# Kernel tuning notes

Hardware: AMD Instinct MI355X
Metric: run time of the kernel (lower is better)

The kernel has to match this reference:

```python
"""Hybrid decoder block with parallel gated token mixers and adaLN conditioning.

Inputs: x (BATCH, SEQ, D_MODEL) float32 residual stream, c (BATCH, D_MODEL) float32
per-sequence conditioning vector, plus per-layer parameters stacked on a leading
DEPTH axis. Output: (BATCH, SEQ, D_MODEL).

Per layer:
  mod = Linear(silu(c)) -> shift1, scale1, gate1, shift2, scale2, gate2
  h   = RMSNorm(x) * (1 + scale1) + shift1
  [u_ssm | cB | cC | cx | g_ssm | g_conv] = h @ W_in   (single combined input projection)
  y_ssm  = GLU(Re(C state) + D u)   with S5 MIMO complex-diagonal state per 16-channel group
  y_conv = cB * causal_depthwise_conv3(cC * cx)
  m = sigmoid(g_ssm) * (y_ssm @ P_ssm) + sigmoid(g_conv) * (y_conv @ P_conv)
  x = x + gate1 * (m @ W_out)
  x = x + gate2 * SquaredReLU-MLP(RMSNorm(x) * (1 + scale2) + shift2)
Final RMSNorm.
"""
import math
import jax, jax.numpy as jnp
from jax import lax

D_MODEL = 1024
BATCH = 32
SEQ = 2048
DEPTH = 1

D_SSM = D_MODEL // 2
SSM_GROUP = 16
N_SSM_GROUPS = D_SSM // SSM_GROUP
SSM_STATE = 64
D_CONV = D_MODEL // 2
CONV_WIDTH = 3
D_FF = 4 * D_MODEL
N_BRANCH = 2
N_MOD = 6
RMS_EPS = 1e-6
DT_MIN = 1e-3
DT_MAX = 1e-1
IN_COLS = D_SSM + 3 * D_CONV + N_BRANCH * D_MODEL


def rmsnorm(x, g):
    xf = x.astype(jnp.float32)
    y = xf * lax.rsqrt(jnp.mean(xf * xf, axis=-1, keepdims=True) + RMS_EPS)
    return (y * g.astype(jnp.float32)).astype(x.dtype)


def modulate(h, shift, scale):
    return h * (1 + scale[:, None, :]) + shift[:, None, :]


def s5_mimo(u, lam_re, lam_im, log_dt, b_re, b_im, c_re, c_im, d_skip):
    """u (B,L,G,H) -> (B,L,G,H). Per group g: complex diagonal state of size P,
    zero-order-hold discretisation, causal linear recurrence via associative scan."""
    f32 = jnp.float32
    n_len = u.shape[1]
    u32 = u.astype(f32)
    lam = lax.complex(lam_re.astype(f32), lam_im.astype(f32))
    dt = jnp.exp(log_dt.astype(f32))[:, None]
    lam_bar = jnp.exp(lam * dt)
    b = lax.complex(b_re.astype(f32), b_im.astype(f32))
    b_bar = ((lam_bar - 1) / lam)[..., None] * b
    bu = jnp.einsum('blgh,gph->blgp', u32.astype(jnp.complex64), b_bar)
    a = jnp.broadcast_to(lam_bar[None, None], (1, n_len) + lam_bar.shape)

    def combine(e1, e2):
        a1, s1 = e1
        a2, s2 = e2
        return a1 * a2, a2 * s1 + s2

    _, states = lax.associative_scan(combine, (a, bu), axis=1)
    c = lax.complex(c_re.astype(f32), c_im.astype(f32))
    y = jnp.real(jnp.einsum('blgp,ghp->blgh', states, c))
    y = y + d_skip.astype(f32) * u32
    return y.astype(u.dtype)


def short_gated_conv(cx, cb, cc, conv_w):
    """y = B * conv_w3(C * x), depthwise causal width-3 conv over positions. (B,L,Dc)"""
    v = cc * cx
    w = conv_w.astype(v.dtype)[:, None, :]
    y = lax.conv_general_dilated(
        v, w, window_strides=(1,), padding=[(CONV_WIDTH - 1, 0)],
        dimension_numbers=('NWC', 'WIO', 'NWC'), feature_group_count=D_CONV)
    return cb * y


def setup_inputs(seed: int = 0) -> dict:
    key = jax.random.key(seed)
    ks = jax.random.split(key, 24)
    f32 = jnp.float32
    G, H, P = N_SSM_GROUPS, SSM_GROUP, SSM_STATE

    def nrm(k, shape, scale):
        return jax.random.normal(k, shape, f32) * scale

    x = jax.random.normal(ks[0], (BATCH, SEQ, D_MODEL), f32)
    c = jax.random.normal(ks[1], (BATCH, D_MODEL), f32)
    norm1_g = 1.0 + nrm(ks[2], (DEPTH, D_MODEL), 0.02)
    norm2_g = 1.0 + nrm(ks[3], (DEPTH, D_MODEL), 0.02)
    w_ada = nrm(ks[4], (DEPTH, D_MODEL, N_MOD * D_MODEL), 0.5 * D_MODEL ** -0.5)
    b_ada = nrm(ks[5], (DEPTH, N_MOD * D_MODEL), 0.01)
    w_in = nrm(ks[6], (DEPTH, D_MODEL, IN_COLS), D_MODEL ** -0.5)
    lam_re = -0.5 + nrm(ks[7], (DEPTH, G, P), 0.02)
    lam_im = math.pi * jnp.arange(P, dtype=f32)[None, None, :] + nrm(ks[8], (DEPTH, G, P), 0.02)
    log_dt = jax.random.uniform(ks[9], (DEPTH, G), f32, math.log(DT_MIN), math.log(DT_MAX))
    b_re = nrm(ks[10], (DEPTH, G, P, H), (2 * H) ** -0.5)
    b_im = nrm(ks[11], (DEPTH, G, P, H), (2 * H) ** -0.5)
    c_re = nrm(ks[12], (DEPTH, G, H, P), P ** -0.5)
    c_im = nrm(ks[13], (DEPTH, G, H, P), P ** -0.5)
    d_skip = nrm(ks[14], (DEPTH, D_SSM), 1.0)
    w_glu = nrm(ks[15], (DEPTH, D_SSM, D_SSM), D_SSM ** -0.5)
    b_glu = nrm(ks[16], (DEPTH, D_SSM), 0.01)
    conv_w = nrm(ks[17], (DEPTH, CONV_WIDTH, D_CONV), CONV_WIDTH ** -0.5)
    w_proj_ssm = nrm(ks[18], (DEPTH, D_SSM, D_MODEL), D_SSM ** -0.5)
    w_proj_conv = nrm(ks[19], (DEPTH, D_CONV, D_MODEL), D_CONV ** -0.5)
    w_out = nrm(ks[20], (DEPTH, D_MODEL, D_MODEL), D_MODEL ** -0.5)
    w_ff1 = nrm(ks[21], (DEPTH, D_MODEL, D_FF), D_MODEL ** -0.5)
    w_ff2 = nrm(ks[22], (DEPTH, D_FF, D_MODEL), D_FF ** -0.5)
    final_g = 1.0 + nrm(ks[23], (D_MODEL,), 0.02)
    return {"x": x, "c": c, "norm1_g": norm1_g, "norm2_g": norm2_g,
            "w_ada": w_ada, "b_ada": b_ada, "w_in": w_in,
            "lam_re": lam_re, "lam_im": lam_im, "log_dt": log_dt,
            "b_re": b_re, "b_im": b_im, "c_re": c_re, "c_im": c_im,
            "d_skip": d_skip, "w_glu": w_glu, "b_glu": b_glu, "conv_w": conv_w,
            "w_proj_ssm": w_proj_ssm, "w_proj_conv": w_proj_conv, "w_out": w_out,
            "w_ff1": w_ff1, "w_ff2": w_ff2, "final_g": final_g}


def reference(x, c, norm1_g, norm2_g, w_ada, b_ada, w_in, lam_re, lam_im, log_dt,
              b_re, b_im, c_re, c_im, d_skip, w_glu, b_glu, conv_w,
              w_proj_ssm, w_proj_conv, w_out, w_ff1, w_ff2, final_g):
    n_b, n_len, _ = x.shape
    split_at = [D_SSM, D_SSM + D_CONV, D_SSM + 2 * D_CONV, D_SSM + 3 * D_CONV,
                D_SSM + 3 * D_CONV + D_MODEL]
    c_act = jax.nn.silu(c)
    for l in range(DEPTH):
        mod = c_act @ w_ada[l] + b_ada[l]
        sh1, sc1, g1, sh2, sc2, g2 = jnp.split(mod, N_MOD, axis=-1)

        h = modulate(rmsnorm(x, norm1_g[l]), sh1, sc1)
        p = h @ w_in[l]
        u_s, cb, cc, cx, gate_s, gate_c = jnp.split(p, split_at, axis=-1)

        u_g = u_s.reshape(n_b, n_len, N_SSM_GROUPS, SSM_GROUP)
        y_s = s5_mimo(u_g, lam_re[l], lam_im[l], log_dt[l], b_re[l], b_im[l],
                      c_re[l], c_im[l], d_skip[l].reshape(N_SSM_GROUPS, SSM_GROUP))
        y_s = jax.nn.gelu(y_s.reshape(n_b, n_len, D_SSM))
        y_s = y_s * jax.nn.sigmoid(y_s @ w_glu[l] + b_glu[l])

        y_c = short_gated_conv(cx, cb, cc, conv_w[l])

        merged = (jax.nn.sigmoid(gate_s) * (y_s @ w_proj_ssm[l])
                  + jax.nn.sigmoid(gate_c) * (y_c @ w_proj_conv[l]))
        x = x + g1[:, None, :] * (merged @ w_out[l])

        h2 = modulate(rmsnorm(x, norm2_g[l]), sh2, sc2)
        f = jnp.square(jax.nn.relu(h2 @ w_ff1[l])) @ w_ff2[l]
        x = x + g2[:, None, :] * f
    return rmsnorm(x, final_g)
```

## Files before the change

kernel.hip:

```cpp
#include <hip/hip_runtime.h>
#include <cstdio>
#include <cstdint>

#define LAS __attribute__((address_space(3)))
#define GAS __attribute__((address_space(1)))
typedef unsigned short bf16_t;
typedef short bf16x8 __attribute__((ext_vector_type(8)));
typedef float f32x4 __attribute__((ext_vector_type(4)));
typedef float f32x2 __attribute__((ext_vector_type(2)));
typedef unsigned u32x4 __attribute__((ext_vector_type(4)));
typedef unsigned u32x2 __attribute__((ext_vector_type(2)));

#ifndef MK_N_LAUNCHES
#define MK_N_LAUNCHES 1
#endif
#ifndef PH_MASK
#define PH_MASK 0xFFFF
#endif

constexpr int D = 1024, BATCH = 32, SEQ = 2048, M = BATCH * SEQ, NPANEL = M / 256;
constexpr int DS = 512, DC = 512, DFF = 4096, INC = 4096, NMOD = 6;
constexpr int NG = 32, NH = 16, NP = 64, CT = 16, NCH = SEQ / CT;
constexpr float RMS_EPS = 1e-6f;

constexpr size_t MiB = 1u << 20;
constexpr size_t WS_CTL = 0, CTL_ZERO_BYTES = 1 * MiB;
constexpr size_t WS_MOD = 1 * MiB;
constexpr size_t WS_WIN = 2 * MiB;
constexpr size_t WS_WGLU = 10 * MiB;
constexpr size_t WS_PSSM = 11 * MiB;
constexpr size_t WS_PCONV = 12 * MiB;
constexpr size_t WS_WOUT = 13 * MiB;
constexpr size_t WS_W1 = 15 * MiB;
constexpr size_t WS_W2 = 23 * MiB;
constexpr size_t WS_BT1 = 31 * MiB;
constexpr size_t WS_BT2 = 33 * MiB;
constexpr size_t WS_L16 = 41 * MiB;
constexpr size_t WS_HN = 48 * MiB;
constexpr size_t WS_U = 176 * MiB;
constexpr size_t WS_CB = 240 * MiB;
constexpr size_t WS_V = 304 * MiB;
constexpr size_t WS_YG = 368 * MiB;
constexpr size_t WS_PANEL = 432 * MiB;
constexpr size_t PANEL_BYTES = 2 * MiB, PL_GS = 0, PL_GC = 512 * 1024, PL_MG = 1024 * 1024, PL_YS = 1536 * 1024, PL_YC = 1792 * 1024;
constexpr size_t WS_END = 944 * MiB;
constexpr int CW_TMO = 0, CW_BAR = 4096;

constexpr int RING_BYTES = 131072;
constexpr int MISC_OFF = 143360;
constexpr int LDS_BYTES = 147456;
constexpr int SSM_SOFF = 65536;
constexpr int NWAVES = 8;

#define RLX_AGENT __ATOMIC_RELAXED, __HIP_MEMORY_SCOPE_AGENT
#define LDS_WAIT() asm volatile("s_waitcnt lgkmcnt(0)" ::: "memory")
#define VM_WAIT() asm volatile("s_waitcnt vmcnt(0)" ::: "memory")

__device__ __forceinline__ unsigned f2bf(float f) { unsigned u = __builtin_bit_cast(unsigned, f); return (u + 0x7fffu + ((u >> 16) & 1u)) >> 16; }
__device__ __forceinline__ unsigned pk2(float lo, float hi) { return f2bf(lo) | (f2bf(hi) << 16); }
__device__ __forceinline__ unsigned cvt_pk_bf16(float lo, float hi) { unsigned r; asm volatile("v_cvt_pk_bf16_f32 %0, %1, %2" : "=v"(r) : "v"(lo), "v"(hi)); return r; }
__device__ __forceinline__ float bf_lo(unsigned w) { return __uint_as_float(w << 16); }
__device__ __forceinline__ float bf_hi(unsigned w) { return __uint_as_float(w & 0xffff0000u); }
__device__ __forceinline__ float fsigmoid(float v) { return __builtin_amdgcn_rcpf(1.0f + __expf(-v)); }
__device__ __forceinline__ float gelu_tanh(float v) { const float u = 0.7978845608028654f * (v + 0.044715f * v * v * v); return v * __builtin_amdgcn_rcpf(1.0f + __expf(-2.0f * u)); }
__device__ __forceinline__ float wave_sum(float v) {
#pragma unroll
    for (int o = 1; o < 64; o <<= 1) v += __shfl_xor(v, o);
    return v;
}

namespace pg8 {
constexpr int BM = 256, BK = 64, HALF = 128, HTB = HALF * BK * 2, STAGE_BYTES = 8 * HTB;
__device__ __forceinline__ int lds_byte(int r, int c) { const int st = (r >> 4) * 2 + (c >> 5), rr = r & 15, cc = c & 31, ob = rr * 64 + cc * 2; return st * 1024 + (ob ^ (((ob >> 9) & 1) << 5)); }
__device__ __forceinline__ void stage_rc(int b, int& R, int& C) { const int st = b / 1024, sb = b % 1024, swz = sb ^ (((sb >> 9) & 1) << 5); R = (st >> 1) * 16 + swz / 64; C = (st & 1) * 32 + (swz % 64) / 2; }
__device__ __forceinline__ int perm32(int rho) { const int n = rho >> 4, i = rho & 15; return 8 * (i >> 2) + 4 * n + (i & 3); }

struct UnitD { const char* A; const char* B; int pn; int part; };

template <class Epi, class Sched, bool ALIGN_EPI, bool SP2>
__device__ __forceinline__ void gemm_phase(LAS unsigned char* lds, const int K, const Sched& S, const Epi& E) {
    int tid_ = threadIdx.x; asm volatile("" : "+v"(tid_));
    const int tid = tid_, wid = __builtin_amdgcn_readfirstlane(tid >> 6), lane = tid & 63, wr = wid >> 2, wc = wid & 3, fr = lane & 15, fq = lane >> 4;
    const int nt = K / BK;
    unsigned voffA[2], voffB[2];
#pragma unroll
    for (int i = 0; i < 2; ++i) { int R, C; stage_rc(tid * 16 + i * 8192, R, C); const int Rb = Epi::PERM ? ((R & ~31) + perm32(R & 31)) : R;
        voffA[i] = (unsigned)(R * K + C) * 2u; voffB[i] = (unsigned)(Rb * K + C) * 2u; }
    const size_t kstep = (size_t)(BK * 2);
    const size_t hstep = (size_t)HALF * K * 2;
    const unsigned ldsw = (unsigned)wid * 1024u;
    const int aoff = lds_byte(wr * 64 + fr, fq * 8), boff = lds_byte(wc * 32 + fr, fq * 8);
#define PG8_SA(b, h) (((b) * 2 + (h)) * HTB)
#define PG8_SB(b, h) ((4 + (b) * 2 + (h)) * HTB)
#define PG8_STAGE(bufoff, gbase, voff) do { _Pragma("unroll") for (int _i = 0; _i < 2; ++_i) \
        __builtin_amdgcn_global_load_lds((const unsigned*)((const char*)(gbase) + (voff)[_i]), (LAS unsigned*)(lds + (bufoff) + ldsw + _i * 8192), 16, 0, 0); } while (0)
#define PG8_LDA(dst, b, h) do { _Pragma("unroll") for (int m = 0; m < 4; ++m) _Pragma("unroll") for (int k = 0; k < 2; ++k) dst[m][k] = *(const LAS bf16x8*)(lds + PG8_SA(b, h) + aoff + m * 2048 + k * 1024); } while (0)
#define PG8_LDB(dst, b, h) do { _Pragma("unroll") for (int n = 0; n < 2; ++n) _Pragma("unroll") for (int k = 0; k < 2; ++k) dst[n][k] = *(const LAS bf16x8*)(lds + PG8_SB(b, h) + boff + n * 2048 + k * 1024); } while (0)
#define PG8_MMA(ai, bj, At, Bt) do { __builtin_amdgcn_s_setprio(1); _Pragma("unroll") for (int m = 0; m < 4; ++m) _Pragma("unroll") for (int n = 0; n < 2; ++n) _Pragma("unroll") for (int k = 0; k < 2; ++k) \
        acc[ai][bj][m][n] = __builtin_amdgcn_mfma_f32_16x16x32_bf16(Bt[n][k], At[m][k], acc[ai][bj][m][n], 0, 0, 0); __builtin_amdgcn_s_setprio(0); } while (0)
#define PG8_WAIT_V(n) asm volatile("s_waitcnt vmcnt(" #n ")" ::: "memory")
#define PG8_WAIT_L(n) asm volatile("s_waitcnt lgkmcnt(" #n ")" ::: "memory")
#define PG8_BAR __builtin_amdgcn_s_barrier()
#define PG8_SCHED __builtin_amdgcn_sched_barrier(0)
    UnitD cur, nxt; int ui = 0;
    if (!S.next(0, cur)) return;
    f32x4 acc[2][2][4][2];
#pragma unroll
    for (int a = 0; a < 2; ++a)
#pragma unroll
        for (int b = 0; b < 2; ++b)
// ... 55 lines not shown
        if constexpr (ALIGN_EPI) { if (wr == 0) PG8_BAR; }
        const bool zero = E(acc, cur, wr, wc, fr, fq);
        if (!has_next) break;
        if (zero) {
#pragma unroll
        for (int a = 0; a < 2; ++a)
#pragma unroll
            for (int b = 0; b < 2; ++b)
#pragma unroll
                for (int m = 0; m < 4; ++m)
#pragma unroll
                    for (int n = 0; n < 2; ++n) acc[a][b][m][n] = (f32x4){0.f, 0.f, 0.f, 0.f};
        }
        cur = nxt; cA = nA; cB = nB; ++ui;
        if constexpr (ALIGN_EPI) { if (wr == 1) PG8_BAR; }
    }
    PG8_WAIT_V(0);
    if constexpr (!ALIGN_EPI) { if (wr == 0) PG8_BAR; }
    PG8_BAR;
#undef PG8_SA
#undef PG8_SB
#undef PG8_STAGE
#undef PG8_LDA
#undef PG8_LDB
#undef PG8_MMA
#undef PG8_WAIT_V
#undef PG8_WAIT_L
#undef PG8_BAR
#undef PG8_SCHED
}
}
using pg8::UnitD;

struct SchedCols { const char* A; const char* B; size_t bstep; int ntiles;
    __device__ __forceinline__ bool next(int i, UnitD& u) const { if (i >= ntiles) return false; u.A = A; u.B = B + (size_t)i * bstep; u.pn = i; u.part = 0; return true; } };
struct SchedMerge { const char* A0; const char* A1; const char* B0; const char* B1; size_t bstep;
    __device__ __forceinline__ bool next(int i, UnitD& u) const { if (i >= 8) return false; const int p = i & 1; u.A = p ? A1 : A0; u.B = (p ? B1 : B0) + (size_t)(i >> 1) * bstep; u.pn = i >> 1; u.part = p; return true; } };

#define EPI_ROWS for (int ai = 0; ai < 2; ++ai) _Pragma("unroll") for (int m = 0; m < 4; ++m)
struct EpiIn { static constexpr bool PERM = true;
    bf16_t* U; bf16_t* CB; bf16_t* V; bf16_t* GS; bf16_t* GC; int row0;
    __device__ __forceinline__ bool operator()(f32x4 (&acc)[2][2][4][2], const UnitD& u, int wr, int wc, int fr, int fq) const {
        asm volatile("" : "+v"(fr), "+v"(fq));
        const int pn = u.pn, cb8 = wc * 32 + 8 * fq;
        if (pn < 2) {
#pragma unroll
            EPI_ROWS { const int rowl = ai * 128 + wr * 64 + m * 16 + fr;
#pragma unroll
                for (int bj = 0; bj < 2; ++bj) { const int c = pn * 256 + bj * 128 + cb8; const f32x4 v0 = acc[ai][bj][m][0], v1 = acc[ai][bj][m][1];
                    u32x4 w; w.x = cvt_pk_bf16(v0[0], v0[1]); w.y = cvt_pk_bf16(v0[2], v0[3]); w.z = cvt_pk_bf16(v1[0], v1[1]); w.w = cvt_pk_bf16(v1[2], v1[3]);
                    *(u32x4*)(U + ((size_t)(c >> 4) * M + (size_t)(row0 + rowl)) * 16 + (c & 15)) = w; } }
        } else if (pn < 4) {
#pragma unroll
            EPI_ROWS { const int rowl = ai * 128 + wr * 64 + m * 16 + fr;
#pragma unroll
                for (int bj = 0; bj < 2; ++bj) { const int c = (pn - 2) * 256 + bj * 128 + cb8; const f32x4 v0 = acc[ai][bj][m][0], v1 = acc[ai][bj][m][1];
                    u32x4 w; w.x = cvt_pk_bf16(v0[0], v0[1]); w.y = cvt_pk_bf16(v0[2], v0[3]); w.z = cvt_pk_bf16(v1[0], v1[1]); w.w = cvt_pk_bf16(v1[2], v1[3]);
                    *(u32x4*)(CB + (size_t)(row0 + rowl) * DC + c) = w; } }
        } else if (pn < 8) {
#pragma unroll
            EPI_ROWS { const int rowl = ai * 128 + wr * 64 + m * 16 + fr; const int c = (pn - 4) * 128 + cb8;
                const f32x4 v0 = acc[ai][0][m][0] * acc[ai][1][m][0], v1 = acc[ai][0][m][1] * acc[ai][1][m][1];
                u32x4 w; w.x = cvt_pk_bf16(v0[0], v0[1]); w.y = cvt_pk_bf16(v0[2], v0[3]); w.z = cvt_pk_bf16(v1[0], v1[1]); w.w = cvt_pk_bf16(v1[2], v1[3]);
                *(u32x4*)(V + (size_t)(row0 + rowl) * DC + c) = w; }
        } else {
            bf16_t* dst = pn < 12 ? GS : GC; const float lo = pn < 12 ? 0.f : 1e-9f;
#pragma unroll
            EPI_ROWS { const int rowl = ai * 128 + wr * 64 + m * 16 + fr;
#pragma unroll
                for (int bj = 0; bj < 2; ++bj) { const int c = ((pn - 8) & 3) * 256 + bj * 128 + cb8; f32x4 v0 = acc[ai][bj][m][0], v1 = acc[ai][bj][m][1];
#pragma unroll
                    for (int j = 0; j < 4; ++j) { v0[j] = fmaxf(fsigmoid(v0[j]), lo); v1[j] = fmaxf(fsigmoid(v1[j]), lo); }
                    u32x4 w; w.x = cvt_pk_bf16(v0[0], v0[1]); w.y = cvt_pk_bf16(v0[2], v0[3]); w.z = cvt_pk_bf16(v1[0], v1[1]); w.w = cvt_pk_bf16(v1[2], v1[3]);
                    *(u32x4*)(dst + (size_t)rowl * D + c) = w; } }
        }
        return true;
    }
};
struct EpiGlu { static constexpr bool PERM = true;
    const bf16_t* YG; const float* bglu; bf16_t* YS; int row0;
    __device__ __forceinline__ bool operator()(f32x4 (&acc)[2][2][4][2], const UnitD& u, int wr, int wc, int fr, int fq) const {
        asm volatile("" : "+v"(fr), "+v"(fq));
        const int cb8 = wc * 32 + 8 * fq;
#pragma unroll
        for (int bj = 0; bj < 2; ++bj) { const int c = u.pn * 256 + bj * 128 + cb8; const f32x4 b0 = *(const f32x4*)(bglu + c), b1 = *(const f32x4*)(bglu + c + 4);
#pragma unroll
            EPI_ROWS { const int rowl = ai * 128 + wr * 64 + m * 16 + fr;
                const u32x4 y = *(const u32x4*)(YG + (size_t)(row0 + rowl) * DS + c); const f32x4 z0 = acc[ai][bj][m][0] + b0, z1 = acc[ai][bj][m][1] + b1;
                u32x4 w; w.x = cvt_pk_bf16(bf_lo(y.x) * fsigmoid(z0[0]), bf_hi(y.x) * fsigmoid(z0[1])); w.y = cvt_pk_bf16(bf_lo(y.y) * fsigmoid(z0[2]), bf_hi(y.y) * fsigmoid(z0[3]));
                w.z = cvt_pk_bf16(bf_lo(y.z) * fsigmoid(z1[0]), bf_hi(y.z) * fsigmoid(z1[1])); w.w = cvt_pk_bf16(bf_lo(y.w) * fsigmoid(z1[2]), bf_hi(y.w) * fsigmoid(z1[3]));
                *(u32x4*)(YS + (size_t)rowl * DS + c) = w; } }
        return true;
    }
};
struct EpiMerge { static constexpr bool PERM = true;
    const bf16_t* GS; const bf16_t* GC; bf16_t* MG;
    __device__ __forceinline__ bool operator()(f32x4 (&acc)[2][2][4][2], const UnitD& u, int wr, int wc, int fr, int fq) const {
        asm volatile("" : "+v"(fr), "+v"(fq));
        const int cb8 = wc * 32 + 8 * fq;
        if (u.part == 0) {
#pragma unroll
            EPI_ROWS { const int rowl = ai * 128 + wr * 64 + m * 16 + fr;
#pragma unroll
                for (int bj = 0; bj < 2; ++bj) { const int c = u.pn * 256 + bj * 128 + cb8;
                    const u32x4 a = *(const u32x4*)(GS + (size_t)rowl * D + c), b = *(const u32x4*)(GC + (size_t)rowl * D + c);
                    f32x4 r0, r1;
                    r0[0] = bf_lo(a.x) * __builtin_amdgcn_rcpf(bf_lo(b.x)); r0[1] = bf_hi(a.x) * __builtin_amdgcn_rcpf(bf_hi(b.x)); r0[2] = bf_lo(a.y) * __builtin_amdgcn_rcpf(bf_lo(b.y)); r0[3] = bf_hi(a.y) * __builtin_amdgcn_rcpf(bf_hi(b.y));
                    r1[0] = bf_lo(a.z) * __builtin_amdgcn_rcpf(bf_lo(b.z)); r1[1] = bf_hi(a.z) * __builtin_amdgcn_rcpf(bf_hi(b.z)); r1[2] = bf_lo(a.w) * __builtin_amdgcn_rcpf(bf_lo(b.w)); r1[3] = bf_hi(a.w) * __builtin_amdgcn_rcpf(bf_hi(b.w));
                    acc[ai][bj][m][0] *= r0; acc[ai][bj][m][1] *= r1; } }
            return false;
        }
#pragma unroll
        EPI_ROWS { const int rowl = ai * 128 + wr * 64 + m * 16 + fr;
#pragma unroll
            for (int bj = 0; bj < 2; ++bj) { const int c = u.pn * 256 + bj * 128 + cb8; const u32x4 b = *(const u32x4*)(GC + (size_t)rowl * D + c);
                const f32x4 v0 = acc[ai][bj][m][0], v1 = acc[ai][bj][m][1];
                u32x4 w; w.x = cvt_pk_bf16(v0[0] * bf_lo(b.x), v0[1] * bf_hi(b.x)); w.y = cvt_pk_bf16(v0[2] * bf_lo(b.y), v0[3] * bf_hi(b.y));
                w.z = cvt_pk_bf16(v1[0] * bf_lo(b.z), v1[1] * bf_hi(b.z)); w.w = cvt_pk_bf16(v1[2] * bf_lo(b.w), v1[3] * bf_hi(b.w));
                *(u32x4*)(MG + (size_t)rowl * D + c) = w; } }
        return true;
    }
};
struct EpiRes { static constexpr bool PERM = false;
    const float* base; const float* gate; float* out;
    __device__ __forceinline__ bool operator()(f32x4 (&acc)[2][2][4][2], const UnitD& u, int wr, int wc, int fr, int fq) const {
        asm volatile("" : "+v"(fr), "+v"(fq));
        const int col0 = u.pn * 256 + wc * 32 + 4 * fq;
        f32x4 gv[2][2];
#pragma unroll
        for (int bj = 0; bj < 2; ++bj)
#pragma unroll
            for (int n = 0; n < 2; ++n) gv[bj][n] = *(const f32x4*)(gate + col0 + bj * 128 + n * 16);
#pragma unroll
        EPI_ROWS { const size_t off = (size_t)(ai * 128 + wr * 64 + m * 16 + fr) * D + col0;
#pragma unroll
            for (int bj = 0; bj < 2; ++bj)
#pragma unroll
                for (int n = 0; n < 2; ++n) { const f32x4 bs = *(const f32x4*)(base + off + bj * 128 + n * 16); *(f32x4*)(out + off + bj * 128 + n * 16) = bs + gv[bj][n] * acc[ai][bj][m][n]; }
            asm volatile("" ::: "memory"); }
        return true;
    }
};
struct EpiRelu2 { static constexpr bool PERM = true;
    bf16_t* HID;
    __device__ __forceinline__ bool operator()(f32x4 (&acc)[2][2][4][2], const UnitD& u, int wr, int wc, int fr, int fq) const {
        asm volatile("" : "+v"(fr), "+v"(fq));
        const int cb8 = wc * 32 + 8 * fq;
#pragma unroll
        EPI_ROWS { const int rowl = ai * 128 + wr * 64 + m * 16 + fr;
#pragma unroll
            for (int bj = 0; bj < 2; ++bj) { const int c = u.pn * 256 + bj * 128 + cb8; f32x4 v0 = acc[ai][bj][m][0], v1 = acc[ai][bj][m][1];
#pragma unroll
                for (int j = 0; j < 4; ++j) { const float a = fmaxf(v0[j], 0.f), b = fmaxf(v1[j], 0.f); v0[j] = a * a; v1[j] = b * b; }
                u32x4 w; w.x = cvt_pk_bf16(v0[0], v0[1]); w.y = cvt_pk_bf16(v0[2], v0[3]); w.z = cvt_pk_bf16(v1[0], v1[1]); w.w = cvt_pk_bf16(v1[2], v1[3]);
                *(u32x4*)(HID + (size_t)rowl * DFF + c) = w; } }
        return true;
    }
};

#define XB_TMO      128
#define XB_XCNT(j)  (256  + 64 * (j))
#define XB_XSUB(j)  (1280 + 64 * (j))
#define XB_XGEN(j)  (2304 + 64 * (j))
#define XB_TOP      3328
#define XB_TOPGEN   3392
#define XCD_BAR_WORDS 3456
#define XB_SPIN_CAP (1u << 18)
__device__ __forceinline__ unsigned xb_ld(unsigned* p)              { return __hip_atomic_load(p, __ATOMIC_RELAXED, __HIP_MEMORY_SCOPE_AGENT); }
__device__ __forceinline__ unsigned xb_add(unsigned* p, unsigned v) { return __hip_atomic_fetch_add(p, v, __ATOMIC_RELAXED, __HIP_MEMORY_SCOPE_AGENT); }
__device__ __forceinline__ unsigned xb_xcc_id() { return (unsigned)__builtin_amdgcn_s_getreg((3 << 11) | 20) & 0xFu; }
#define XB_SPIN(cond, bar) do { unsigned _sp = 0; while (cond) { __builtin_amdgcn_s_sleep(1); \
    if ((++_sp & 255u) == 0u) { if (xb_ld(&(bar)[XB_TMO])) break; if (_sp > XB_SPIN_CAP) { atomicAdd(&(bar)[XB_TMO], 1u); break; } } } } while (0)
struct XcdBarrier { unsigned* bar; unsigned x; volatile LAS unsigned* st; };
__device__ __forceinline__ XcdBarrier xcd_barrier_post(unsigned* bar, volatile LAS unsigned* st) {
    XcdBarrier b; b.bar = bar; b.x = xb_xcc_id(); b.st = st;
    if (threadIdx.x == 0) (void)xb_add(&bar[XB_XCNT(b.x)], 1u);
    return b;
}
__device__ __forceinline__ void xcd_barrier_complete(unsigned* bar, unsigned x, unsigned& nloc, unsigned& nx) {
    const unsigned G = gridDim.x * gridDim.y * gridDim.z;
// ... 202 lines not shown
            for (int q = 0; q < 8; ++q) { const int piece = tid + 512 * q, row = piece >> 5, slot = piece & 31; const u32x4 val = *(const u32x4*)(Ub + (size_t)piece * 8);
                *(LAS u32x4*)(lds + row * 512 + ((slot ^ (row & 15)) << 4)) = val; }
            __syncthreads();
#pragma unroll 1
            for (int r = 0; r < 8; ++r) { f32x4 acc = (f32x4){0.f, 0.f, 0.f, 0.f}; const int row = 16 * r + fr;
#pragma unroll
                for (int kk = 0; kk < 8; ++kk) { const bf16x8 af = *(const LAS bf16x8*)(lds + row * 512 + (((4 * kk + fq) ^ fr) << 4)); acc = __builtin_amdgcn_mfma_f32_16x16x32_bf16(b1f[kk], af, acc, 0, 0, 0); }
                const int rho = row + 1; *(LAS f32x4*)(lds + SSM_SOFF + rho * 512 + (((4 * wave + fq) ^ (rho & 15)) << 4)) = acc; }
            __syncthreads();
            if (wave == 0) { float sr = 0.f, si = 0.f;
#pragma unroll 8
                for (int c = 0; c < NCH; ++c) { const int rho = c + 1; LAS f32x2* ap = (LAS f32x2*)(lds + SSM_SOFF + rho * 512 + (((lane >> 1) ^ (rho & 15)) << 4) + (lane & 1) * 8);
                    const f32x2 v = *ap; const float nr = l16r * sr - l16i * si + v[0], ni = l16r * si + l16i * sr + v[1]; sr = nr; si = ni;
                    const unsigned rh = f2bf(sr), ih = f2bf(si); const unsigned rl = f2bf(sr - __uint_as_float(rh << 16)), il = f2bf(si - __uint_as_float(ih << 16));
                    u32x2 o; o.x = rh | (rl << 16); o.y = ih | (il << 16); *(LAS u32x2*)ap = o; } }
            __syncthreads();
#pragma unroll 1
            for (int r = 0; r < 8; ++r) { f32x4 a0 = (f32x4){0.f, 0.f, 0.f, 0.f}, a1 = a0; const int row = 16 * r + fr;
#pragma unroll
                for (int kk = 0; kk < 8; ++kk) { const bf16x8 af = *(const LAS bf16x8*)(lds + row * 512 + (((4 * kk + fq) ^ fr) << 4));
                    a0 = __builtin_amdgcn_mfma_f32_16x16x32_bf16(b2f[0][kk], af, a0, 0, 0, 0); a1 = __builtin_amdgcn_mfma_f32_16x16x32_bf16(b2f[1][kk], af, a1, 0, 0, 0); }
#pragma unroll
                for (int kk = 0; kk < 8; ++kk) { const bf16x8 af = *(const LAS bf16x8*)(lds + SSM_SOFF + row * 512 + (((4 * kk + fq) ^ (row & 15)) << 4));
                    a0 = __builtin_amdgcn_mfma_f32_16x16x32_bf16(b2f[0][8 + kk], af, a0, 0, 0, 0); a1 = __builtin_amdgcn_mfma_f32_16x16x32_bf16(b2f[1][8 + kk], af, a1, 0, 0, 0); }
                const size_t tok = (size_t)b * SEQ + 16 * row + 2 * wave;
                u32x2 o0, o1; o0.x = cvt_pk_bf16(gelu_tanh(a0[0]), gelu_tanh(a0[1])); o0.y = cvt_pk_bf16(gelu_tanh(a0[2]), gelu_tanh(a0[3]));
                o1.x = cvt_pk_bf16(gelu_tanh(a1[0]), gelu_tanh(a1[1])); o1.y = cvt_pk_bf16(gelu_tanh(a1[2]), gelu_tanh(a1[3]));
                *(u32x2*)(YG + tok * DS + g * 16 + 4 * fq) = o0; *(u32x2*)(YG + (tok + 1) * DS + g * 16 + 4 * fq) = o1; }
            __syncthreads();
        }
    }
}

struct Args { const float* in[24]; float* out; unsigned char* ws; int ph_lo, ph_hi, li, pad; };
__global__ void __launch_bounds__(NWAVES * 64, 2) mega_fwd(Args args) {
    extern __shared__ __attribute__((aligned(16))) unsigned char lds_raw[];
    LAS unsigned char* lds = (LAS unsigned char*)lds_raw;
    volatile LAS unsigned* MISC = (volatile LAS unsigned*)(lds + MISC_OFF);
    const int tid = threadIdx.x, lane = tid & 63, wave = __builtin_amdgcn_readfirstlane(tid >> 6);
    const int G = gridDim.x; const int bx = blockIdx.x; const int vcu = (G % 8 == 0) ? (bx % 8) * (G / 8) + bx / 8 : bx;
    unsigned char* ws = args.ws;
    unsigned* ctl = (unsigned*)(ws + WS_CTL);
    const float* x = args.in[0]; const float* cvec = args.in[1]; const float* norm1_g = args.in[2]; const float* norm2_g = args.in[3];
    const float* w_ada = args.in[4]; const float* b_ada = args.in[5]; const float* w_in = args.in[6];
    const float* lam_re = args.in[7]; const float* lam_im = args.in[8]; const float* log_dt = args.in[9];
    const float* b_re = args.in[10]; const float* b_im = args.in[11]; const float* c_re = args.in[12]; const float* c_im = args.in[13];
    const float* d_skip = args.in[14]; const float* w_glu = args.in[15]; const float* b_glu = args.in[16]; const float* conv_w = args.in[17];
    const float* w_proj_ssm = args.in[18]; const float* w_proj_conv = args.in[19]; const float* w_out = args.in[20];
    const float* w_ff1 = args.in[21]; const float* w_ff2 = args.in[22]; const float* final_g = args.in[23];
    float* out = args.out;
    float* mod = (float*)(ws + WS_MOD);
    bf16_t* WinT = (bf16_t*)(ws + WS_WIN); bf16_t* WgluT = (bf16_t*)(ws + WS_WGLU); bf16_t* PssmT = (bf16_t*)(ws + WS_PSSM); bf16_t* PconvT = (bf16_t*)(ws + WS_PCONV);
    bf16_t* WoutT = (bf16_t*)(ws + WS_WOUT); bf16_t* W1T = (bf16_t*)(ws + WS_W1); bf16_t* W2T = (bf16_t*)(ws + WS_W2);
    bf16_t* Bt1 = (bf16_t*)(ws + WS_BT1); bf16_t* Bt2 = (bf16_t*)(ws + WS_BT2); float* lam16 = (float*)(ws + WS_L16);
    bf16_t* HN = (bf16_t*)(ws + WS_HN); bf16_t* Ub = (bf16_t*)(ws + WS_U); bf16_t* CBb = (bf16_t*)(ws + WS_CB); bf16_t* Vb = (bf16_t*)(ws + WS_V); bf16_t* YGb = (bf16_t*)(ws + WS_YG);

    if (tid < 32) MISC[tid] = 0u;
    __syncthreads();
    XcdBarrier bar; bar.bar = ctl + CW_BAR + args.li * XCD_BAR_WORDS; bar.x = 0; bar.st = nullptr;
    if (MK_N_LAUNCHES == 1) bar = xcd_barrier_post(ctl + CW_BAR, MISC + 8);
    const int lo = args.ph_lo, hi = args.ph_hi;
#define IN(k) (lo <= (k) && (k) < hi)
#define BOTH(k) (IN(k) && IN((k) + 1))

    if ((PH_MASK & 1) && IN(0)) {
        for (int it = vcu; it < 128; it += G) {
            if (it < 96) mod_item(lds, it, cvec, w_ada, b_ada, mod, tid, wave, lane);
            else ssm_mats_item(lds, it - 96, lam_re, lam_im, log_dt, b_re, b_im, c_re, c_im, d_skip, Bt1, Bt2, lam16, tid);
        }
        {
            LAS float* scr = (LAS float*)(lds + wave * 16384);
            int gw, NGW; if (G > 128) { gw = (vcu - 128) * NWAVES + wave; NGW = (G - 128) * NWAVES; } else { gw = vcu * NWAVES + wave; NGW = G * NWAVES; }
            constexpr int I_IN = (D / 64) * (INC / 32), I_GLU = (DS / 64) * (DS / 32), I_PS = (DS / 64) * (D / 32), I_PC = I_PS, I_OUT = (D / 64) * (D / 32), I_1 = (D / 64) * (DFF / 32), I_2 = (DFF / 64) * (D / 32);
            constexpr int NITEMS = I_IN + I_GLU + I_PS + I_PC + I_OUT + I_1 + I_2;
            if (gw >= 0) for (int it = gw; it < NITEMS; it += NGW) {
                int r = it;
                if (r < I_IN) { const int nb = r % (INC / 32), kb = r / (INC / 32); transpose_item(w_in, D, INC, WinT, 64 * kb, map_in(32 * nb), 32 * nb, scr, lane); continue; } r -= I_IN;
                if (r < I_GLU) { const int nb = r % (DS / 32), kb = r / (DS / 32); transpose_item(w_glu, DS, DS, WgluT, 64 * kb, 32 * nb, 32 * nb, scr, lane); continue; } r -= I_GLU;
                if (r < I_PS) { const int nb = r % (D / 32), kb = r / (D / 32); transpose_item(w_proj_ssm, DS, D, PssmT, 64 * kb, 32 * nb, 32 * nb, scr, lane); continue; } r -= I_PS;
                if (r < I_PC) { const int nb = r % (D / 32), kb = r / (D / 32); transpose_item(w_proj_conv, DC, D, PconvT, 64 * kb, 32 * nb, 32 * nb, scr, lane); continue; } r -= I_PC;
                if (r < I_OUT) { const int nb = r % (D / 32), kb = r / (D / 32); transpose_item(w_out, D, D, WoutT, 64 * kb, 32 * nb, 32 * nb, scr, lane); continue; } r -= I_OUT;
                if (r < I_1) { const int nb = r % (DFF / 32), kb = r / (DFF / 32); transpose_item(w_ff1, D, DFF, W1T, 64 * kb, 32 * nb, 32 * nb, scr, lane); continue; } r -= I_1;
                { const int nb = r % (D / 32), kb = r / (D / 32); transpose_item(w_ff2, DFF, D, W2T, 64 * kb, 32 * nb, 32 * nb, scr, lane); }
            }
        }
        if (BOTH(0)) xcd_barrier(bar);
    }

    if ((PH_MASK & 2) && IN(1)) {
        for (int pm = vcu; pm < NPANEL; pm += G) {
            const int b = pm >> 3; const float* modb = mod + (size_t)b * (NMOD * D);
            bf16_t* HNp = HN + (size_t)pm * 256 * D; unsigned char* pl = ws + WS_PANEL + (size_t)pm * PANEL_BYTES;
            norm_mod_rows(x + (size_t)pm * 256 * D, norm1_g, modb + 0 * D, modb + 1 * D, HNp, wave, lane);
            VM_WAIT(); __syncthreads();
            SchedCols S{(const char*)HNp, (const char*)WinT, (size_t)256 * D * 2, INC / 256};
            EpiIn E{Ub, CBb, Vb, (bf16_t*)(pl + PL_GS), (bf16_t*)(pl + PL_GC), pm * 256};
            pg8::gemm_phase<EpiIn, SchedCols, true, true>(lds, D, S, E);
            VM_WAIT(); __syncthreads();
        }
        if (BOTH(1)) xcd_barrier(bar);
    }

    if ((PH_MASK & 4) && IN(2)) {
        for (int pm = vcu; pm < NPANEL; pm += G) {
            unsigned char* pl = ws + WS_PANEL + (size_t)pm * PANEL_BYTES;
            conv_panel(CBb, Vb, conv_w, (bf16_t*)(pl + PL_YC), pm, tid);
        }
        ssm_phase(lds, Ub, Bt1, Bt2, lam16, YGb, vcu, G, tid, wave, lane);
        if (BOTH(2)) xcd_barrier(bar);
    }

    if ((PH_MASK & 8) && IN(3)) {
        for (int pm = vcu; pm < NPANEL; pm += G) {
            const int b = pm >> 3; const float* modb = mod + (size_t)b * (NMOD * D);
            unsigned char* pl = ws + WS_PANEL + (size_t)pm * PANEL_BYTES;
            bf16_t* GSp = (bf16_t*)(pl + PL_GS); bf16_t* GCp = (bf16_t*)(pl + PL_GC); bf16_t* MGp = (bf16_t*)(pl + PL_MG); bf16_t* YSp = (bf16_t*)(pl + PL_YS); bf16_t* YCp = (bf16_t*)(pl + PL_YC);
            bf16_t* HIDp = (bf16_t*)pl; bf16_t* HNp = HN + (size_t)pm * 256 * D;
            const float* xp = x + (size_t)pm * 256 * D; float* op = out + (size_t)pm * 256 * D;
            VM_WAIT(); __syncthreads();
            if (PH_MASK & 16) {
                SchedCols S{(const char*)(YGb + (size_t)pm * 256 * DS), (const char*)WgluT, (size_t)256 * DS * 2, DS / 256};
                EpiGlu E{YGb, b_glu, YSp, pm * 256};
                pg8::gemm_phase<EpiGlu, SchedCols, true, true>(lds, DS, S, E);
            }
            VM_WAIT(); __syncthreads();
            if (PH_MASK & 32) {
                SchedMerge S{(const char*)YSp, (const char*)YCp, (const char*)PssmT, (const char*)PconvT, (size_t)256 * DS * 2};
                EpiMerge E{GSp, GCp, MGp};
                pg8::gemm_phase<EpiMerge, SchedMerge, true, true>(lds, DS, S, E);
            }
            VM_WAIT(); __syncthreads();
            if (PH_MASK & 64) {
                SchedCols S{(const char*)MGp, (const char*)WoutT, (size_t)256 * D * 2, D / 256};
                EpiRes E{xp, modb + 2 * D, op};
                pg8::gemm_phase<EpiRes, SchedCols, true, true>(lds, D, S, E);
            }
            VM_WAIT(); __syncthreads();
            if (PH_MASK & 512) norm_mod_rows(op, norm2_g, modb + 3 * D, modb + 4 * D, HNp, wave, lane);
            VM_WAIT(); __syncthreads();
            if (PH_MASK & 128) {
                SchedCols S{(const char*)HNp, (const char*)W1T, (size_t)256 * D * 2, DFF / 256};
                EpiRelu2 E{HIDp};
                pg8::gemm_phase<EpiRelu2, SchedCols, true, true>(lds, D, S, E);
            }
            VM_WAIT(); __syncthreads();
            if (PH_MASK & 256) {
                SchedCols S{(const char*)HIDp, (const char*)W2T, (size_t)256 * DFF * 2, D / 256};
                EpiRes E{op, modb + 5 * D, op};
                pg8::gemm_phase<EpiRes, SchedCols, true, true>(lds, DFF, S, E);
            }
            VM_WAIT(); __syncthreads();
            if (PH_MASK & 1024) final_norm_rows(op, final_g, wave, lane);
        }
    }
#undef IN
#undef BOTH
}

extern "C" void kernel_launch(void* const* d_in, const int* in_sizes, int n_in, void* d_out, int out_size, void* d_ws, size_t ws_size, hipStream_t stream) {
    static int grid = 0;
    if (grid == 0) {
        if (n_in != 24 || in_sizes[0] != M * D || out_size != M * D || ws_size < WS_END) { fprintf(stderr, "kernel_launch: unexpected shapes (n_in %d, in0 %d, out %d, ws %zu); nothing launched\n", n_in, n_in > 0 ? in_sizes[0] : -1, out_size, ws_size); grid = -1; return; }
        int dev = 0, cus = 0, per_cu = 0;
        if (hipGetDevice(&dev) != hipSuccess || hipDeviceGetAttribute(&cus, hipDeviceAttributeMultiprocessorCount, dev) != hipSuccess) { fprintf(stderr, "kernel_launch: device query failed\n"); grid = -1; return; }
        if (hipFuncSetAttribute((const void*)mega_fwd, hipFuncAttributeMaxDynamicSharedMemorySize, LDS_BYTES) != hipSuccess) { fprintf(stderr, "kernel_launch: hipFuncSetAttribute failed\n"); grid = -1; return; }
        if (hipOccupancyMaxActiveBlocksPerMultiprocessor(&per_cu, (const void*)mega_fwd, NWAVES * 64, LDS_BYTES) != hipSuccess || per_cu < 1) { fprintf(stderr, "kernel_launch: occupancy query reports %d workgroups per CU\n", per_cu); (void)hipGetLastError(); grid = -1; return; }
        grid = cus;
        if (grid > NPANEL) grid = NPANEL;
    }
    if (grid < 0) return;
    if (hipMemsetAsync((char*)d_ws + WS_CTL, 0, CTL_ZERO_BYTES, stream) != hipSuccess) { fprintf(stderr, "kernel_launch: memset failed\n"); return; }
    Args a{};
    for (int i = 0; i < 24; ++i) a.in[i] = (const float*)d_in[i];
    a.out = (float*)d_out; a.ws = (unsigned char*)d_ws;
    for (int li = 0; li < MK_N_LAUNCHES; ++li) {
        if (MK_N_LAUNCHES == 1) { a.ph_lo = 0; a.ph_hi = 4; } else { a.ph_lo = li; a.ph_hi = li + 1; }
        a.li = li;
        hipLaunchKernelGGL(mega_fwd, dim3(grid), dim3(NWAVES * 64), LDS_BYTES, stream, a);
        const hipError_t le = hipPeekAtLastError();
        if (le != hipSuccess) { fprintf(stderr, "kernel_launch: launch %d failed: %s\n", li, hipGetErrorName(le)); break; }
    }
}
```

Measured before the change: 2.615 ms.

## Split fused per-panel GEMM chain into grid-wide phases with grouped tile scheduling

Replaces the per-panel sequential chain (norm, GLU, merge, out-proj, norm2, FF1, FF2, final norm) with eleven grid-wide phases separated by cross-CU barriers. Each GEMM phase now distributes (panel, column-tile) units across all workgroups using a grouped schedule that keeps neighbouring CUs on shared A/B tiles, which should improve load balance and cache reuse. It adds REP_MASK/XP_MODE knobs that repeat phases for timing experiments. In exchange it pays more grid barriers and loses per-panel locality of intermediates between stages.

```diff
diff --git a/kernel.hip b/kernel.hip
--- a/kernel.hip
+++ b/kernel.hip
@@ -14,8 +14,11 @@
 #ifndef MK_N_LAUNCHES
 #define MK_N_LAUNCHES 1
 #endif
-#ifndef PH_MASK
-#define PH_MASK 0xFFFF
+#ifndef XP_MODE
+#define XP_MODE 4
+#endif
+#ifndef REP_MASK
+#define REP_MASK 0
 #endif
 
 constexpr int D = 1024, BATCH = 32, SEQ = 2048, M = BATCH * SEQ, NPANEL = M / 256;
@@ -75,7 +78,7 @@
 __device__ __forceinline__ void stage_rc(int b, int& R, int& C) { const int st = b / 1024, sb = b % 1024, swz = sb ^ (((sb >> 9) & 1) << 5); R = (st >> 1) * 16 + swz / 64; C = (st & 1) * 32 + (swz % 64) / 2; }
 __device__ __forceinline__ int perm32(int rho) { const int n = rho >> 4, i = rho & 15; return 8 * (i >> 2) + 4 * n + (i & 3); }
 
-struct UnitD { const char* A; const char* B; int pn; int part; };
+struct UnitD { const char* A; const char* B; int pm; int pn; int part; int pad; };
 
 template <class Epi, class Sched, bool ALIGN_EPI, bool SP2>
 __device__ __forceinline__ void gemm_phase(LAS unsigned char* lds, const int K, const Sched& S, const Epi& E) {
@@ -197,17 +200,27 @@
 }
 using pg8::UnitD;
 
-struct SchedCols { const char* A; const char* B; size_t bstep; int ntiles;
-    __device__ __forceinline__ bool next(int i, UnitD& u) const { if (i >= ntiles) return false; u.A = A; u.B = B + (size_t)i * bstep; u.pn = i; u.part = 0; return true; } };
-struct SchedMerge { const char* A0; const char* A1; const char* B0; const char* B1; size_t bstep;
-    __device__ __forceinline__ bool next(int i, UnitD& u) const { if (i >= 8) return false; const int p = i & 1; u.A = p ? A1 : A0; u.B = (p ? B1 : B0) + (size_t)(i >> 1) * bstep; u.pn = i >> 1; u.part = p; return true; } };
+struct SchedGrp {
+    const char* A0; const char* A1; const char* B0; const char* B1; size_t astep, bstep; int NT, nparts, vcu, G;
+    __device__ __forceinline__ bool next(int i, UnitD& u) const {
+        const int part = nparts == 2 ? (i & 1) : 0, j = nparts == 2 ? (i >> 1) : i;
+        int pm, pn;
+        if (G == 256) {
+            const int x32 = vcu & ~31, l = vcu & 31;
+            if (NT == 2) { if (j >= 2) return false; pm = x32 + 16 * j + (l >> 1); pn = l & 1; }
+            else { const int ntg = NT >> 2; if (j >= NT) return false; pm = x32 + 8 * (j / ntg) + (l >> 2); pn = 4 * (j % ntg) + (l & 3); }
+        } else { const long id = (long)j * G + vcu; if (id >= (long)NPANEL * NT) return false; pm = (int)(id / NT); pn = (int)(id % NT); }
+        u.A = (part ? A1 : A0) + (size_t)pm * astep; u.B = (part ? B1 : B0) + (size_t)pn * bstep; u.pm = pm; u.pn = pn; u.part = part; u.pad = 0; return true;
+    }
+};
 
 #define EPI_ROWS for (int ai = 0; ai < 2; ++ai) _Pragma("unroll") for (int m = 0; m < 4; ++m)
+#define PANEL_PTR(pm, off) ((bf16_t*)(panels + (size_t)(pm) * PANEL_BYTES + (off)))
 struct EpiIn { static constexpr bool PERM = true;
-    bf16_t* U; bf16_t* CB; bf16_t* V; bf16_t* GS; bf16_t* GC; int row0;
+    bf16_t* U; bf16_t* CB; bf16_t* V; unsigned char* panels;
     __device__ __forceinline__ bool operator()(f32x4 (&acc)[2][2][4][2], const UnitD& u, int wr, int wc, int fr, int fq) const {
         asm volatile("" : "+v"(fr), "+v"(fq));
-        const int pn = u.pn, cb8 = wc * 32 + 8 * fq;
+        const int pn = u.pn, cb8 = wc * 32 + 8 * fq, row0 = u.pm * 256;
         if (pn < 2) {
 #pragma unroll
             EPI_ROWS { const int rowl = ai * 128 + wr * 64 + m * 16 + fr;
@@ -229,7 +242,7 @@
                 u32x4 w; w.x = cvt_pk_bf16(v0[0], v0[1]); w.y = cvt_pk_bf16(v0[2], v0[3]); w.z = cvt_pk_bf16(v1[0], v1[1]); w.w = cvt_pk_bf16(v1[2], v1[3]);
                 *(u32x4*)(V + (size_t)(row0 + rowl) * DC + c) = w; }
         } else {
-            bf16_t* dst = pn < 12 ? GS : GC; const float lo = pn < 12 ? 0.f : 1e-9f;
+            bf16_t* dst = PANEL_PTR(u.pm, pn < 12 ? PL_GS : PL_GC); const float lo = pn < 12 ? 0.f : 1e-9f;
 #pragma unroll
             EPI_ROWS { const int rowl = ai * 128 + wr * 64 + m * 16 + fr;
 #pragma unroll
@@ -243,10 +256,10 @@
     }
 };
 struct EpiGlu { static constexpr bool PERM = true;
-    const bf16_t* YG; const float* bglu; bf16_t* YS; int row0;
+    const bf16_t* YG; const float* bglu; unsigned char* panels;
     __device__ __forceinline__ bool operator()(f32x4 (&acc)[2][2][4][2], const UnitD& u, int wr, int wc, int fr, int fq) const {
         asm volatile("" : "+v"(fr), "+v"(fq));
-        const int cb8 = wc * 32 + 8 * fq;
+        const int cb8 = wc * 32 + 8 * fq, row0 = u.pm * 256; bf16_t* YS = PANEL_PTR(u.pm, PL_YS);
 #pragma unroll
         for (int bj = 0; bj < 2; ++bj) { const int c = u.pn * 256 + bj * 128 + cb8; const f32x4 b0 = *(const f32x4*)(bglu + c), b1 = *(const f32x4*)(bglu + c + 4);
 #pragma unroll
@@ -259,10 +272,10 @@
     }
 };
 struct EpiMerge { static constexpr bool PERM = true;
-    const bf16_t* GS; const bf16_t* GC; bf16_t* MG;
+    unsigned char* panels;
     __device__ __forceinline__ bool operator()(f32x4 (&acc)[2][2][4][2], const UnitD& u, int wr, int wc, int fr, int fq) const {
         asm volatile("" : "+v"(fr), "+v"(fq));
-        const int cb8 = wc * 32 + 8 * fq;
+        const int cb8 = wc * 32 + 8 * fq; const bf16_t* GS = PANEL_PTR(u.pm, PL_GS); const bf16_t* GC = PANEL_PTR(u.pm, PL_GC); bf16_t* MG = PANEL_PTR(u.pm, PL_MG);
         if (u.part == 0) {
 #pragma unroll
             EPI_ROWS { const int rowl = ai * 128 + wr * 64 + m * 16 + fr;
@@ -287,30 +300,31 @@
     }
 };
 struct EpiRes { static constexpr bool PERM = false;
-    const float* base; const float* gate; float* out;
+    const float* base; const float* mod; float* out; int goff; int zero_gate;
     __device__ __forceinline__ bool operator()(f32x4 (&acc)[2][2][4][2], const UnitD& u, int wr, int wc, int fr, int fq) const {
         asm volatile("" : "+v"(fr), "+v"(fq));
-        const int col0 = u.pn * 256 + wc * 32 + 4 * fq;
+        const int col0 = u.pn * 256 + wc * 32 + 4 * fq; const float* gate = mod + (size_t)(u.pm >> 3) * (NMOD * D) + goff;
+        const float* bp = base + (size_t)u.pm * 256 * D; float* op = out + (size_t)u.pm * 256 * D;
         f32x4 gv[2][2];
 #pragma unroll
         for (int bj = 0; bj < 2; ++bj)
 #pragma unroll
-            for (int n = 0; n < 2; ++n) gv[bj][n] = *(const f32x4*)(gate + col0 + bj * 128 + n * 16);
+            for (int n = 0; n < 2; ++n) { gv[bj][n] = *(const f32x4*)(gate + col0 + bj * 128 + n * 16); if (zero_gate) gv[bj][n] = (f32x4){0.f, 0.f, 0.f, 0.f}; }
 #pragma unroll
         EPI_ROWS { const size_t off = (size_t)(ai * 128 + wr * 64 + m * 16 + fr) * D + col0;
 #pragma unroll
             for (int bj = 0; bj < 2; ++bj)
 #pragma unroll
-                for (int n = 0; n < 2; ++n) { const f32x4 bs = *(const f32x4*)(base + off + bj * 128 + n * 16); *(f32x4*)(out + off + bj * 128 + n * 16) = bs + gv[bj][n] * acc[ai][bj][m][n]; }
+                for (int n = 0; n < 2; ++n) { const f32x4 bs = *(const f32x4*)(bp + off + bj * 128 + n * 16); *(f32x4*)(op + off + bj * 128 + n * 16) = bs + gv[bj][n] * acc[ai][bj][m][n]; }
             asm volatile("" ::: "memory"); }
         return true;
     }
 };
 struct EpiRelu2 { static constexpr bool PERM = true;
-    bf16_t* HID;
+    unsigned char* panels;
     __device__ __forceinline__ bool operator()(f32x4 (&acc)[2][2][4][2], const UnitD& u, int wr, int wc, int fr, int fq) const {
         asm volatile("" : "+v"(fr), "+v"(fq));
-        const int cb8 = wc * 32 + 8 * fq;
+        const int cb8 = wc * 32 + 8 * fq; bf16_t* HID = PANEL_PTR(u.pm, 0);
 #pragma unroll
         EPI_ROWS { const int rowl = ai * 128 + wr * 64 + m * 16 + fr;
 #pragma unroll
@@ -579,6 +593,7 @@
     }
 }
 
+constexpr int NPHASE = 11;
 struct Args { const float* in[24]; float* out; unsigned char* ws; int ph_lo, ph_hi, li, pad; };
 __global__ void __launch_bounds__(NWAVES * 64, 2) mega_fwd(Args args) {
     extern __shared__ __attribute__((aligned(16))) unsigned char lds_raw[];
@@ -601,16 +616,21 @@
     bf16_t* WoutT = (bf16_t*)(ws + WS_WOUT); bf16_t* W1T = (bf16_t*)(ws + WS_W1); bf16_t* W2T = (bf16_t*)(ws + WS_W2);
     bf16_t* Bt1 = (bf16_t*)(ws + WS_BT1); bf16_t* Bt2 = (bf16_t*)(ws + WS_BT2); float* lam16 = (float*)(ws + WS_L16);
     bf16_t* HN = (bf16_t*)(ws + WS_HN); bf16_t* Ub = (bf16_t*)(ws + WS_U); bf16_t* CBb = (bf16_t*)(ws + WS_CB); bf16_t* Vb = (bf16_t*)(ws + WS_V); bf16_t* YGb = (bf16_t*)(ws + WS_YG);
+    unsigned char* panels = ws + WS_PANEL;
 
     if (tid < 32) MISC[tid] = 0u;
     __syncthreads();
-    XcdBarrier bar; bar.bar = ctl + CW_BAR + args.li * XCD_BAR_WORDS; bar.x = 0; bar.st = nullptr;
+    XcdBarrier bar; bar.bar = ctl + CW_BAR; bar.x = 0; bar.st = nullptr;
     if (MK_N_LAUNCHES == 1) bar = xcd_barrier_post(ctl + CW_BAR, MISC + 8);
     const int lo = args.ph_lo, hi = args.ph_hi;
 #define IN(k) (lo <= (k) && (k) < hi)
 #define BOTH(k) (IN(k) && IN((k) + 1))
-
-    if ((PH_MASK & 1) && IN(0)) {
+#define NREP(k) (((REP_MASK >> (k)) & 1) ? 2 : 1)
+#define SEAM(k) do { if (BOTH(k)) xcd_barrier(bar); } while (0)
+
+    if (IN(0)) {
+#pragma unroll 1
+      for (int rep = 0; rep < NREP(0); ++rep) {
         for (int it = vcu; it < 128; it += G) {
             if (it < 96) mod_item(lds, it, cvec, w_ada, b_ada, mod, tid, wave, lane);
             else ssm_mats_item(lds, it - 96, lam_re, lam_im, log_dt, b_re, b_im, c_re, c_im, d_skip, Bt1, Bt2, lam16, tid);
@@ -631,77 +651,93 @@
                 { const int nb = r % (D / 32), kb = r / (D / 32); transpose_item(w_ff2, DFF, D, W2T, 64 * kb, 32 * nb, 32 * nb, scr, lane); }
             }
         }
-        if (BOTH(0)) xcd_barrier(bar);
-    }
-
-    if ((PH_MASK & 2) && IN(1)) {
-        for (int pm = vcu; pm < NPANEL; pm += G) {
-            const int b = pm >> 3; const float* modb = mod + (size_t)b * (NMOD * D);
-            bf16_t* HNp = HN + (size_t)pm * 256 * D; unsigned char* pl = ws + WS_PANEL + (size_t)pm * PANEL_BYTES;
-            norm_mod_rows(x + (size_t)pm * 256 * D, norm1_g, modb + 0 * D, modb + 1 * D, HNp, wave, lane);
-            VM_WAIT(); __syncthreads();
-            SchedCols S{(const char*)HNp, (const char*)WinT, (size_t)256 * D * 2, INC / 256};
-            EpiIn E{Ub, CBb, Vb, (bf16_t*)(pl + PL_GS), (bf16_t*)(pl + PL_GC), pm * 256};
-            pg8::gemm_phase<EpiIn, SchedCols, true, true>(lds, D, S, E);
-            VM_WAIT(); __syncthreads();
-        }
-        if (BOTH(1)) xcd_barrier(bar);
-    }
-
-    if ((PH_MASK & 4) && IN(2)) {
-        for (int pm = vcu; pm < NPANEL; pm += G) {
-            unsigned char* pl = ws + WS_PANEL + (size_t)pm * PANEL_BYTES;
-            conv_panel(CBb, Vb, conv_w, (bf16_t*)(pl + PL_YC), pm, tid);
-        }
+        __syncthreads();
+      }
+      SEAM(0);
+    }
+    if (IN(1)) {
+#pragma unroll 1
+      for (int rep = 0; rep < NREP(1); ++rep)
+        for (int pm = vcu; pm < NPANEL; pm += G) { const float* modb = mod + (size_t)(pm >> 3) * (NMOD * D);
+            norm_mod_rows(x + (size_t)pm * 256 * D, norm1_g, modb + 0 * D, modb + 1 * D, HN + (size_t)pm * 256 * D, wave, lane); }
+      SEAM(1);
+    }
+    if (IN(2)) {
+#pragma unroll 1
+      for (int rep = 0; rep < NREP(2); ++rep) {
+        SchedGrp S{(const char*)HN, (const char*)HN, (const char*)WinT, (const char*)WinT, (size_t)256 * D * 2, (size_t)256 * D * 2, INC / 256, 1, vcu, G};
+        EpiIn E{Ub, CBb, Vb, panels};
+        pg8::gemm_phase<EpiIn, SchedGrp, true, true>(lds, D, S, E);
+      }
+      SEAM(2);
+    }
+    if (IN(3)) {
+#pragma unroll 1
+      for (int rep = 0; rep < NREP(3); ++rep) {
+        for (int pm = vcu; pm < NPANEL; pm += G) conv_panel(CBb, Vb, conv_w, PANEL_PTR(pm, PL_YC), pm, tid);
         ssm_phase(lds, Ub, Bt1, Bt2, lam16, YGb, vcu, G, tid, wave, lane);
-        if (BOTH(2)) xcd_barrier(bar);
-    }
-
-    if ((PH_MASK & 8) && IN(3)) {
-        for (int pm = vcu; pm < NPANEL; pm += G) {
-            const int b = pm >> 3; const float* modb = mod + (size_t)b * (NMOD * D);
-            unsigned char* pl = ws + WS_PANEL + (size_t)pm * PANEL_BYTES;
-            bf16_t* GSp = (bf16_t*)(pl + PL_GS); bf16_t* GCp = (bf16_t*)(pl + PL_GC); bf16_t* MGp = (bf16_t*)(pl + PL_MG); bf16_t* YSp = (bf16_t*)(pl + PL_YS); bf16_t* YCp = (bf16_t*)(pl + PL_YC);
-            bf16_t* HIDp = (bf16_t*)pl; bf16_t* HNp = HN + (size_t)pm * 256 * D;
-            const float* xp = x + (size_t)pm * 256 * D; float* op = out + (size_t)pm * 256 * D;
-            VM_WAIT(); __syncthreads();
-            if (PH_MASK & 16) {
-                SchedCols S{(const char*)(YGb + (size_t)pm * 256 * DS), (const char*)WgluT, (size_t)256 * DS * 2, DS / 256};
-                EpiGlu E{YGb, b_glu, YSp, pm * 256};
-                pg8::gemm_phase<EpiGlu, SchedCols, true, true>(lds, DS, S, E);
-            }
-            VM_WAIT(); __syncthreads();
-            if (PH_MASK & 32) {
-                SchedMerge S{(const char*)YSp, (const char*)YCp, (const char*)PssmT, (const char*)PconvT, (size_t)256 * DS * 2};
-                EpiMerge E{GSp, GCp, MGp};
-                pg8::gemm_phase<EpiMerge, SchedMerge, true, true>(lds, DS, S, E);
-            }
-            VM_WAIT(); __syncthreads();
-            if (PH_MASK & 64) {
-                SchedCols S{(const char*)MGp, (const char*)WoutT, (size_t)256 * D * 2, D / 256};
-                EpiRes E{xp, modb + 2 * D, op};
-                pg8::gemm_phase<EpiRes, SchedCols, true, true>(lds, D, S, E);
-            }
-            VM_WAIT(); __syncthreads();
-            if (PH_MASK & 512) norm_mod_rows(op, norm2_g, modb + 3 * D, modb + 4 * D, HNp, wave, lane);
-            VM_WAIT(); __syncthreads();
-            if (PH_MASK & 128) {
-                SchedCols S{(const char*)HNp, (const char*)W1T, (size_t)256 * D * 2, DFF / 256};
-                EpiRelu2 E{HIDp};
-                pg8::gemm_phase<EpiRelu2, SchedCols, true, true>(lds, D, S, E);
-            }
-            VM_WAIT(); __syncthreads();
-            if (PH_MASK & 256) {
-                SchedCols S{(const char*)HIDp, (const char*)W2T, (size_t)256 * DFF * 2, D / 256};
-                EpiRes E{op, modb + 5 * D, op};
-                pg8::gemm_phase<EpiRes, SchedCols, true, true>(lds, DFF, S, E);
-            }
-            VM_WAIT(); __syncthreads();
-            if (PH_MASK & 1024) final_norm_rows(op, final_g, wave, lane);
-        }
+      }
+      SEAM(3);
+    }
+    if (IN(4)) {
+#pragma unroll 1
+      for (int rep = 0; rep < NREP(4); ++rep) {
+        SchedGrp S{(const char*)YGb, (const char*)YGb, (const char*)WgluT, (const char*)WgluT, (size_t)256 * DS * 2, (size_t)256 * DS * 2, DS / 256, 1, vcu, G};
+        EpiGlu E{YGb, b_glu, panels};
+        pg8::gemm_phase<EpiGlu, SchedGrp, true, true>(lds, DS, S, E);
+      }
+      SEAM(4);
+    }
+    if (IN(5)) {
+#pragma unroll 1
+      for (int rep = 0; rep < NREP(5); ++rep) {
+        SchedGrp S{(const char*)(panels + PL_YS), (const char*)(panels + PL_YC), (const char*)PssmT, (const char*)PconvT, PANEL_BYTES, (size_t)256 * DS * 2, D / 256, 2, vcu, G};
+        EpiMerge E{panels};
+        pg8::gemm_phase<EpiMerge, SchedGrp, true, true>(lds, DS, S, E);
+      }
+      SEAM(5);
+    }
+    if (IN(6)) {
+#pragma unroll 1
+      for (int rep = 0; rep < NREP(6); ++rep) {
+        SchedGrp S{(const char*)(panels + PL_MG), (const char*)(panels + PL_MG), (const char*)WoutT, (const char*)WoutT, PANEL_BYTES, (size_t)256 * D * 2, D / 256, 1, vcu, G};
+        EpiRes E{x, mod, out, 2 * D, 0};
+        pg8::gemm_phase<EpiRes, SchedGrp, true, true>(lds, D, S, E);
+      }
+      SEAM(6);
+    }
+    if (IN(7)) {
+#pragma unroll 1
+      for (int rep = 0; rep < NREP(7); ++rep)
+        for (int pm = vcu; pm < NPANEL; pm += G) { const float* modb = mod + (size_t)(pm >> 3) * (NMOD * D);
+            norm_mod_rows(out + (size_t)pm * 256 * D, norm2_g, modb + 3 * D, modb + 4 * D, HN + (size_t)pm * 256 * D, wave, lane); }
+      SEAM(7);
+    }
+    if (IN(8)) {
+#pragma unroll 1
+      for (int rep = 0; rep < NREP(8); ++rep) {
+        SchedGrp S{(const char*)HN, (const char*)HN, (const char*)W1T, (const char*)W1T, (size_t)256 * D * 2, (size_t)256 * D * 2, DFF / 256, 1, vcu, G};
+        EpiRelu2 E{panels};
+        pg8::gemm_phase<EpiRelu2, SchedGrp, true, true>(lds, D, S, E);
+      }
+      SEAM(8);
+    }
+    if (IN(9)) {
+#pragma unroll 1
+      for (int rep = 0; rep < NREP(9); ++rep) {
+        SchedGrp S{(const char*)panels, (const char*)panels, (const char*)W2T, (const char*)W2T, PANEL_BYTES, (size_t)256 * DFF * 2, D / 256, 1, vcu, G};
+        EpiRes E{out, mod, out, 5 * D, (NREP(9) == 2 && rep == 0) ? 1 : 0};
+        pg8::gemm_phase<EpiRes, SchedGrp, true, true>(lds, DFF, S, E);
+      }
+      SEAM(9);
+    }
+    if (IN(10)) {
+        for (int pm = vcu; pm < NPANEL; pm += G) final_norm_rows(out + (size_t)pm * 256 * D, final_g, wave, lane);
     }
 #undef IN
 #undef BOTH
+#undef NREP
+#undef SEAM
 }
 
 extern "C" void kernel_launch(void* const* d_in, const int* in_sizes, int n_in, void* d_out, int out_size, void* d_ws, size_t ws_size, hipStream_t stream) {
@@ -721,7 +757,7 @@
     for (int i = 0; i < 24; ++i) a.in[i] = (const float*)d_in[i];
     a.out = (float*)d_out; a.ws = (unsigned char*)d_ws;
     for (int li = 0; li < MK_N_LAUNCHES; ++li) {
-        if (MK_N_LAUNCHES == 1) { a.ph_lo = 0; a.ph_hi = 4; } else { a.ph_lo = li; a.ph_hi = li + 1; }
+        if (MK_N_LAUNCHES == 1) { a.ph_lo = 0; a.ph_hi = NPHASE; } else { a.ph_lo = li; a.ph_hi = li + 1; }
         a.li = li;
         hipLaunchKernelGGL(mega_fwd, dim3(grid), dim3(NWAVES * 64), LDS_BYTES, stream, a);
         const hipError_t le = hipPeekAtLastError();
```

Measured after the change: 2.308 ms. 1.13x faster.
